# Optimization experiments

Measured on AMD Instinct MI355X. Metric: run time of the kernel, lower is better.

## Reference

```python
import math
import jax, jax.numpy as jnp
from jax import lax
import numpy as np

D_MODEL = 1024
BATCH = 16
SEQ = 256
DEPTH = 2
DEC_BATCH = 2
DEC_SEQ = 1024
PAST_LEN = 512

GRID_W = 64
HEAD_DIM = 64
MIX_A = D_MODEL // 2
MIX_B = D_MODEL // 4
MIX_C = D_MODEL - MIX_A - MIX_B
N_HEADS_A = MIX_A // (2 * HEAD_DIM)
KEY_DIM_B = HEAD_DIM
VAL_DIM_B = HEAD_DIM
N_HEADS_B = MIX_B // VAL_DIM_B
N_HEADS_C = MIX_C // HEAD_DIM
N_KV_C = N_HEADS_C // 2
GQA_GROUP = N_HEADS_C // N_KV_C
D_FF = 4 * D_MODEL
Q_BLOCK = 128
CHUNK = 64
ROPE_THETA = 10000.0
ROPE_AXIS_PAIRS = HEAD_DIM // 4
ALPHA = (2 * DEPTH) ** 0.25
BETA = (8 * DEPTH) ** -0.25
LN_EPS = 1e-6
RMS_EPS = 1e-6
F_MIN = 1e-6
PROJ_SIZES = (MIX_A, MIX_A, MIX_A,
              N_HEADS_B * KEY_DIM_B, N_HEADS_B * KEY_DIM_B,
              N_HEADS_B * KEY_DIM_B,
              N_HEADS_B * VAL_DIM_B, N_HEADS_B * VAL_DIM_B,
              MIX_C, N_KV_C * HEAD_DIM, N_KV_C * HEAD_DIM)
N_IN = sum(PROJ_SIZES)


def _layernorm(x, g, b):
    xf = x.astype(jnp.float32)
    mu = jnp.mean(xf, axis=-1, keepdims=True)
    var = jnp.mean(jnp.square(xf - mu), axis=-1, keepdims=True)
    return ((xf - mu) * lax.rsqrt(var + LN_EPS)).astype(x.dtype) * g + b


def _rmsnorm(x, g):
    xf = x.astype(jnp.float32)
    y = xf * lax.rsqrt(jnp.mean(jnp.square(xf), axis=-1, keepdims=True) + RMS_EPS)
    return y.astype(x.dtype) * g


def _axial_rope_tables(n_tokens):
    rows = n_tokens // GRID_W
    row = jnp.repeat(jnp.arange(rows, dtype=jnp.float32), GRID_W)
    col = (jnp.arange(rows * GRID_W) % GRID_W).astype(jnp.float32)
    inv = ROPE_THETA ** (-jnp.arange(ROPE_AXIS_PAIRS, dtype=jnp.float32) / ROPE_AXIS_PAIRS)
    ang = jnp.concatenate([row[:, None] * inv, col[:, None] * inv], axis=-1)
    return jnp.cos(ang), jnp.sin(ang)


def _apply_rope(x, cos, sin):
    shp = x.shape
    bshape = (1, cos.shape[0]) + (1,) * (x.ndim - 3) + (cos.shape[1],)
    c, s = cos.reshape(bshape), sin.reshape(bshape)
    xf = x.astype(jnp.float32).reshape(shp[:-1] + (HEAD_DIM // 2, 2))
    x1, x2 = xf[..., 0], xf[..., 1]
    out = jnp.stack([x1 * c - x2 * s, x1 * s + x2 * c], axis=-1)
    return out.reshape(shp).astype(x.dtype)


def _query_block_sweep(fn, q):
    B, T = q.shape[:2]
    nb = T // Q_BLOCK
    qb = jnp.moveaxis(q.reshape((B, nb, Q_BLOCK) + q.shape[2:]), 1, 0)
    out = jnp.moveaxis(lax.map(fn, qb), 0, 1)
    return out.reshape((B, T) + out.shape[3:])


def _diff_attn_block(qb, k, v, lam):
    s = jnp.einsum('bqhmd,bkhmd->bhmqk', qb, k).astype(jnp.float32) * HEAD_DIM ** -0.5
    p = jax.nn.softmax(s, axis=-1)
    w = p[:, :, 0] - lam * p[:, :, 1]
    return jnp.einsum('bhqk,bkhe->bqhe', w.astype(v.dtype), v)


def _gqa_block(qb, k, v):
    s = jnp.einsum('bqngd,bknd->bngqk', qb, k).astype(jnp.float32) * HEAD_DIM ** -0.5
    p = jax.nn.softmax(s, axis=-1).astype(v.dtype)
    return jnp.einsum('bngqk,bknd->bqngd', p, v)


def _log_forget(x, lb):
    lb = lb.astype(jnp.float32)
    f = lb + (1.0 - lb) * jax.nn.sigmoid(x.astype(jnp.float32))
    return jnp.log(jnp.maximum(f, F_MIN))


def _hgrn2_scan(q, k, v, g, s0):
    B, T, H, DK = q.shape
    DV = v.shape[-1]
    nc = T // CHUNK

    def chunks(a):
        a = a.astype(jnp.float32).reshape((B, nc, CHUNK) + a.shape[2:])
        return jnp.moveaxis(a, 1, 0)

    causal = jnp.tril(jnp.ones((CHUNK, CHUNK), dtype=bool))[None, :, :, None, None]

    def step(S, xs):
        qc, kc, vc, gc = xs
        b = jnp.cumsum(gc, axis=1)
        o_inter = jnp.einsum('bthk,bhkv->bthv', qc * jnp.exp(b), S)
        diff = b[:, :, None] - b[:, None, :]
        decay = jnp.where(causal, jnp.exp(jnp.where(causal, diff, 0.0)), 0.0)
        attn = jnp.einsum('bthk,bshk,btshk->bths', qc, kc, decay)
        o_intra = jnp.einsum('bths,bshv->bthv', attn, vc)
        b_end = b[:, -1]
        S = jnp.exp(b_end)[..., None] * S + jnp.einsum(
            'bshk,bshv->bhkv', kc * jnp.exp(b_end[:, None] - b), vc)
        return S, o_inter + o_intra

    s_fin, o = lax.scan(step, s0.astype(jnp.float32), (chunks(q), chunks(k), chunks(v), chunks(g)))
    return jnp.moveaxis(o, 0, 1).reshape(B, T, H, DV), s_fin


def _token_mixer(h, lp, li, rope, ctx):
    B, T, _ = h.shape
    z = h @ lp['w_in']
    qa, ka, va, qb, fb_f, fb_b, ib, gb, qc, kc, vc = jnp.split(
        z, np.cumsum(PROJ_SIZES)[:-1].tolist(), axis=-1)
    qa = qa.reshape(B, T, N_HEADS_A, 2, HEAD_DIM)
    ka = ka.reshape(B, T, N_HEADS_A, 2, HEAD_DIM)
    va = va.reshape(B, T, N_HEADS_A, 2 * HEAD_DIM)
    qc = _rmsnorm(qc.reshape(B, T, N_HEADS_C, HEAD_DIM), lp['qnorm_g'])
    kc = _rmsnorm(kc.reshape(B, T, N_KV_C, HEAD_DIM), lp['knorm_g'])
    vc = vc.reshape(B, T, N_KV_C, HEAD_DIM)
    if ctx is None:
        ka_all, va_all, kc_all, vc_all = ka, va, kc, vc
        s0_f = s0_b = jnp.zeros((B, N_HEADS_B, KEY_DIM_B, VAL_DIM_B), jnp.float32)
    else:
        cos, sin = rope
        qa = _apply_rope(qa, cos, sin)
        qc = _apply_rope(qc, cos, sin)
        ka_all = jnp.concatenate([_apply_rope(ka, cos, sin), ctx[0]], axis=1)
        va_all = jnp.concatenate([va, ctx[1]], axis=1)
        kc_all = jnp.concatenate([_apply_rope(kc, cos, sin), ctx[2]], axis=1)
        vc_all = jnp.concatenate([vc, ctx[3]], axis=1)
        s0_f, s0_b = ctx[4], ctx[5]

    lam_init = 0.8 - 0.6 * math.exp(-0.3 * li)
    lam = (jnp.exp(jnp.sum(lp['lam_q1'].astype(jnp.float32) * lp['lam_k1'].astype(jnp.float32)))
           - jnp.exp(jnp.sum(lp['lam_q2'].astype(jnp.float32) * lp['lam_k2'].astype(jnp.float32)))
           + lam_init)
    oa = _query_block_sweep(lambda q: _diff_attn_block(q, ka_all, va_all, lam), qa)
    oa = _rmsnorm(oa, lp['subln_g']) * (1.0 - lam_init)

    g_f = _log_forget(fb_f, lp['lb_fwd']).reshape(B, T, N_HEADS_B, KEY_DIM_B)
    g_b = _log_forget(fb_b, lp['lb_bwd']).reshape(B, T, N_HEADS_B, KEY_DIM_B)
    qb = jax.nn.silu(qb).reshape(B, T, N_HEADS_B, KEY_DIM_B)
    vb = ib.reshape(B, T, N_HEADS_B, VAL_DIM_B)
    flip = lambda a: jnp.flip(a, axis=1)
    o_f, s_f = _hgrn2_scan(qb, -jnp.expm1(g_f), vb, g_f, s0_f)
    o_b, s_b = _hgrn2_scan(flip(qb), -jnp.expm1(flip(g_b)), flip(vb), flip(g_b), s0_b)
    ob = (o_f + flip(o_b)).astype(h.dtype)
    ob = _rmsnorm(ob, lp['gnorm_g']) * jax.nn.silu(gb.reshape(B, T, N_HEADS_B, VAL_DIM_B))

    oc = _query_block_sweep(lambda q: _gqa_block(q, kc_all, vc_all),
                            qc.reshape(B, T, N_KV_C, GQA_GROUP, HEAD_DIM))

    mixed = jnp.concatenate([oa.reshape(B, T, MIX_A), ob.reshape(B, T, MIX_B),
                             oc.reshape(B, T, MIX_C)], axis=-1)
    own = (ka, va, kc, vc, s_f.astype(h.dtype), s_b.astype(h.dtype))
    return mixed @ lp['w_out'], own


def _layer(x, mod, lp, li, rope, ctx):
    sh1, sc1, g1, sh2, sc2, g2 = jnp.split(mod, 6, axis=-1)
    m, own = _token_mixer(x * (1.0 + sc1) + sh1, lp, li, rope, ctx)
    x = _layernorm(ALPHA * x + g1 * m, lp['ln1_g'], lp['ln1_b'])
    hid = jnp.square(jax.nn.relu((x * (1.0 + sc2) + sh2) @ lp['w_ff1']))
    x = _layernorm(ALPHA * x + g2 * (hid @ lp['w_ff2']), lp['ln2_g'], lp['ln2_b'])
    return x, own


def setup_inputs(seed: int = 0) -> dict:
    key = jax.random.key(seed)
    ks = jax.random.split(key, 32)
    f32 = jnp.float32
    nrm = lambda k, shape, s=1.0: s * jax.random.normal(k, shape, f32)
    return {
        'x_prompt': nrm(ks[0], (BATCH, SEQ, D_MODEL)),
        'x_sample': nrm(ks[1], (DEC_BATCH, DEC_SEQ, D_MODEL)),
        'cache_a_k': nrm(ks[2], (DEC_BATCH, DEPTH, PAST_LEN, N_HEADS_A, 2, HEAD_DIM)),
        'cache_a_v': nrm(ks[3], (DEC_BATCH, DEPTH, PAST_LEN, N_HEADS_A, 2 * HEAD_DIM)),
        'cache_c_k': nrm(ks[4], (DEC_BATCH, DEPTH, PAST_LEN, N_KV_C, HEAD_DIM)),
        'cache_c_v': nrm(ks[5], (DEC_BATCH, DEPTH, PAST_LEN, N_KV_C, HEAD_DIM)),
        'state_b_fwd': nrm(ks[6], (DEC_BATCH, DEPTH, N_HEADS_B, KEY_DIM_B, VAL_DIM_B)),
        'state_b_bwd': nrm(ks[7], (DEC_BATCH, DEPTH, N_HEADS_B, KEY_DIM_B, VAL_DIM_B)),
        'c': nrm(ks[8], (DEC_BATCH, D_MODEL)),
        'c_ctx': nrm(ks[9], (D_MODEL,)),
        'w_ada': nrm(ks[10], (DEPTH, D_MODEL, 6 * D_MODEL), 0.5 * D_MODEL ** -0.5),
        'b_ada': nrm(ks[11], (DEPTH, 6 * D_MODEL), 0.02),
        'w_in': nrm(ks[12], (DEPTH, D_MODEL, N_IN), D_MODEL ** -0.5),
        'w_out': nrm(ks[13], (DEPTH, MIX_A + MIX_B + MIX_C, D_MODEL), BETA * (MIX_A + MIX_B + MIX_C) ** -0.5),
        'lam_q1': nrm(ks[14], (DEPTH, HEAD_DIM), 0.1),
        'lam_k1': nrm(ks[15], (DEPTH, HEAD_DIM), 0.1),
        'lam_q2': nrm(ks[16], (DEPTH, HEAD_DIM), 0.1),
        'lam_k2': nrm(ks[17], (DEPTH, HEAD_DIM), 0.1),
        'subln_g': 1.0 + nrm(ks[18], (DEPTH, 2 * HEAD_DIM), 0.02),
        'lb_logits_fwd': nrm(ks[19], (DEPTH, N_HEADS_B * KEY_DIM_B), 0.5),
        'lb_logits_bwd': nrm(ks[20], (DEPTH, N_HEADS_B * KEY_DIM_B), 0.5),
        'gnorm_g': 1.0 + nrm(ks[21], (DEPTH, VAL_DIM_B), 0.02),
        'qnorm_g': 1.0 + nrm(ks[22], (DEPTH, HEAD_DIM), 0.02),
        'knorm_g': 1.0 + nrm(ks[23], (DEPTH, HEAD_DIM), 0.02),
        'ln1_g': 1.0 + nrm(ks[24], (DEPTH, D_MODEL), 0.02),
        'ln1_b': nrm(ks[25], (DEPTH, D_MODEL), 0.02),
        'ln2_g': 1.0 + nrm(ks[26], (DEPTH, D_MODEL), 0.02),
        'ln2_b': nrm(ks[27], (DEPTH, D_MODEL), 0.02),
        'w_ff1': nrm(ks[28], (DEPTH, D_MODEL, D_FF), D_MODEL ** -0.5),
        'w_ff2': nrm(ks[29], (DEPTH, D_FF, D_MODEL), BETA * D_FF ** -0.5),
    }


def reference(x_prompt, x_sample, cache_a_k, cache_a_v, cache_c_k, cache_c_v, state_b_fwd,
              state_b_bwd, c, c_ctx, w_ada, b_ada, w_in, w_out, lam_q1, lam_k1, lam_q2, lam_k2,
              subln_g, lb_logits_fwd, lb_logits_bwd, gnorm_g, qnorm_g, knorm_g, ln1_g, ln1_b,
              ln2_g, ln2_b, w_ff1, w_ff2):
    sm_f = jax.nn.softmax(lb_logits_fwd.astype(jnp.float32), axis=0)
    sm_b = jax.nn.softmax(lb_logits_bwd.astype(jnp.float32), axis=0)
# ... rest of the reference not shown
```

## Files before the change

### kernel.hip

```cpp
#include <hip/hip_runtime.h>
#include <hip/hip_cooperative_groups.h>
#include <stdint.h>
#include <stdio.h>
namespace cg = cooperative_groups;

#ifndef MULTI_LAUNCH
#define MULTI_LAUNCH 0
#endif

#define DI __device__ __forceinline__
typedef unsigned short u16;
using bf16x8 = __attribute__((ext_vector_type(8))) short;
using f32x4 = __attribute__((ext_vector_type(4))) float;
typedef __bf16 bf2_t __attribute__((ext_vector_type(2)));
typedef float f2_t __attribute__((ext_vector_type(2)));
typedef unsigned u32x4 __attribute__((ext_vector_type(4)));
typedef unsigned u32x2 __attribute__((ext_vector_type(2)));

constexpr int D = 1024, NTOK = 6144, NCTX = 4096, NIN = 3328, DFF = 4096;
constexpr float ALPHA = 1.41421356237309515f;
constexpr float LOG2E = 1.44269504088896341f;
constexpr int LDS_BYTES = 75776;
constexpr int NPHASE = 18;

// ... 17 lines not shown
constexpr size_t O_DEC = O_KV + (size_t)768 * 4096 * 4;
constexpr size_t O_MIXED = O_DEC + (size_t)768 * 64 * 4;
constexpr size_t O_XPRE1 = O_MIXED + (size_t)NTOK * 1024 * 2;
constexpr size_t O_ST1 = O_XPRE1 + (size_t)NTOK * 1024 * 4;
constexpr size_t O_XPRE2 = O_ST1 + (size_t)NTOK * 32 * 4;
constexpr size_t O_ST2 = O_XPRE2 + (size_t)NTOK * 1024 * 4;
constexpr size_t O_ABF = O_ST2 + (size_t)NTOK * 32 * 4;
constexpr size_t O_HQ = O_ABF + (size_t)NTOK * 1024 * 2;
constexpr size_t O_HGF = O_HQ + (size_t)NTOK * 256 * 4;
constexpr size_t O_HGB = O_HGF + (size_t)NTOK * 256 * 4;
constexpr size_t O_HI = O_HGB + (size_t)NTOK * 256 * 4;
constexpr size_t O_HSG = O_HI + (size_t)NTOK * 256 * 4;
constexpr size_t O_OI = O_HSG + (size_t)NTOK * 256 * 4;
constexpr size_t O_QE = O_OI + (size_t)2 * NTOK * 256 * 4;
constexpr size_t O_END1 = O_QE + (size_t)2 * NTOK * 256 * 4;
constexpr size_t O_HID = O_HQ;
constexpr size_t O_END2 = O_HID + (size_t)NTOK * 4096 * 2;
static_assert(O_END2 <= O_END1, "HID alias must fit");
static_assert(O_END1 <= (size_t)256 * 1024 * 1024, "workspace too big");

constexpr size_t OUT_YP = 0, OUT_YS = 4194304, OUT_AK = 6291456, OUT_AV = 10485760, OUT_CK = 14680064,
                 OUT_CV = 15728640, OUT_SF = 16777216, OUT_SB = 17301504;

struct P {
  const float* in[30];
  float* out;
  char* ws;
};

DI unsigned pack2(float a, float b) {
  f2_t v = {a, b};
  bf2_t r = __builtin_convertvector(v, bf2_t);
  return __builtin_bit_cast(unsigned, r);
}
DI u16 f2bf(float x) { return (u16)(pack2(x, 0.f) & 0xffffu); }
DI float ex2(float x) { return __builtin_amdgcn_exp2f(x); }
DI float siluf(float x) { return x / (1.f + expf(-x)); }
DI float shx(float v, int m) { return __shfl_xor(v, m, 64); }
DI float red16(float x) {
  x += __builtin_bit_cast(float, __builtin_amdgcn_update_dpp(0, __builtin_bit_cast(int, x), 0xB1, 0xF, 0xF, true));
  x += __builtin_bit_cast(float, __builtin_amdgcn_update_dpp(0, __builtin_bit_cast(int, x), 0x4E, 0xF, 0xF, true));
  x += __builtin_bit_cast(float, __builtin_amdgcn_update_dpp(0, __builtin_bit_cast(int, x), 0x141, 0xF, 0xF, true));
  x += __builtin_bit_cast(float, __builtin_amdgcn_update_dpp(0, __builtin_bit_cast(int, x), 0x140, 0xF, 0xF, true));
  return x;
}
DI float xor1(float x) { return __builtin_bit_cast(float, __builtin_amdgcn_update_dpp(0, __builtin_bit_cast(int, x), 0xB1, 0xF, 0xF, true)); }
DI int ltid() { int t = threadIdx.x; asm volatile("" : "+v"(t)); return t; }
#define MFMA16(a, b, c) __builtin_amdgcn_mfma_f32_16x16x32_bf16((a), (b), (c), 0, 0, 0)

DI void p0_mod(const P& p, int item, char* smem) {
  float* ssilu = (float*)smem;
  float* red = ssilu + 3072;
  const int tid = ltid();
  __syncthreads();
  for (int i = tid; i < 3072; i += 256) {
    int w = i >> 10, k = i & 1023;
    float v = (w == 0) ? p.in[9][k] : p.in[8][(w - 1) * 1024 + k];
    ssilu[i] = siluf(v);
  }
  __syncthreads();
  const int li = item / 96, j0 = (item % 96) * 64;
  const int c4 = tid & 15, kp = tid >> 4;
  const float* W = p.in[10] + (size_t)li * 1024 * 6144 + j0 + c4 * 4;
  float4 a0 = {0, 0, 0, 0}, a1 = a0, a2 = a0;
#pragma unroll 16
  for (int kk = 0; kk < 64; ++kk) {
    int k = kp * 64 + kk;
    float4 w4 = *(const float4*)(W + (size_t)k * 6144);
    float s0 = ssilu[k], s1 = ssilu[1024 + k], s2 = ssilu[2048 + k];
    a0.x += s0 * w4.x; a0.y += s0 * w4.y; a0.z += s0 * w4.z; a0.w += s0 * w4.w;
    a1.x += s1 * w4.x; a1.y += s1 * w4.y; a1.z += s1 * w4.z; a1.w += s1 * w4.w;
    a2.x += s2 * w4.x; a2.y += s2 * w4.y; a2.z += s2 * w4.z; a2.w += s2 * w4.w;
  }
  *(float4*)(red + (kp * 3 + 0) * 64 + c4 * 4) = a0;
  *(float4*)(red + (kp * 3 + 1) * 64 + c4 * 4) = a1;
  *(float4*)(red + (kp * 3 + 2) * 64 + c4 * 4) = a2;
  __syncthreads();
  if (tid < 192) {
    int w = tid >> 6, c = tid & 63;
    float s = p.in[11][li * 6144 + j0 + c];
    for (int q = 0; q < 16; ++q) s += red[(q * 3 + w) * 64 + c];
    ((float*)(p.ws + O_MODS))[(li * 3 + w) * 6144 + j0 + c] = s;
  }
}

DI void p0_rope(const P& p, int item) {
  float* R = (float*)(p.ws + O_ROPE);
  for (int i = ltid(); i < 4096; i += 256) {
    int idx = item * 4096 + i;
    int t = idx >> 5, pp = idx & 31;
    float inv = powf(10000.f, -(float)(pp & 15) / 16.f);
    float pos = (pp < 16) ? (float)(t >> 6) : (float)(t & 63);
    float ang = pos * inv;
    R[idx * 2] = cosf(ang);
    R[idx * 2 + 1] = sinf(ang);
  }
}

DI void p0_copyk(const P& p, int item, bool isA) {
  const int W = isA ? 512 : 128;
  const float* src = isA ? p.in[2] : p.in[4];
  u16* dst = (u16*)(p.ws + (isA ? O_KALAT : O_KCLAT));
  for (int i = 0; i < 4; ++i) {
    size_t e = (size_t)item * 4096 + (size_t)(ltid() + 256 * i) * 4;
    float4 v = *(const float4*)(src + e);
    int c = (int)(e % W);
    size_t r = e / W;
    int pp = (int)(r % 512);
    int bl = (int)(r / 512);
    int b = bl >> 1, li = bl & 1;
    uint2 o;
    o.x = pack2(v.x, v.y);
    o.y = pack2(v.z, v.w);
    *(uint2*)(dst + ((size_t)((li * 2 + b) * 1536 + 1024 + pp)) * W + c) = o;
  }
}

struct TDesc { const float* src; int sstride; u16* dst; int dstride; };

DI TDesc tdesc(const P& p, int t) {
  constexpr int T_IN = 1664, T_OUT = 512, T_FF1 = 2048, T_FF2 = 2048, T_AV = 256;
  TDesc d;
  if (t < T_IN) {
    int li = t / 832, r = t % 832, kt = r / 52, nt = r % 52;
    d.src = p.in[12] + (size_t)li * 1024 * NIN + (size_t)(kt * 64) * NIN + nt * 64; d.sstride = NIN;
    d.dst = (u16*)(p.ws + O_WTIN) + (size_t)li * NIN * 1024 + (size_t)(nt * 64) * 1024 + kt * 64; d.dstride = 1024;
  } else if ((t -= T_IN) < T_OUT) {
    int li = t / 256, r = t % 256, kt = r / 16, nt = r % 16;
    d.src = p.in[13] + (size_t)li * 1024 * 1024 + (size_t)(kt * 64) * 1024 + nt * 64; d.sstride = 1024;
    d.dst = (u16*)(p.ws + O_WTOUT) + (size_t)li * 1024 * 1024 + (size_t)(nt * 64) * 1024 + kt * 64; d.dstride = 1024;
  } else if ((t -= T_OUT) < T_FF1) {
    int li = t / 1024, r = t % 1024, kt = r / 64, nt = r % 64;
    d.src = p.in[28] + (size_t)li * 1024 * DFF + (size_t)(kt * 64) * DFF + nt * 64; d.sstride = DFF;
    d.dst = (u16*)(p.ws + O_WTFF1) + (size_t)li * DFF * 1024 + (size_t)(nt * 64) * 1024 + kt * 64; d.dstride = 1024;
  } else if ((t -= T_FF1) < T_FF2) {
    int li = t / 1024, r = t % 1024, kt = r / 16, nt = r % 16;
    d.src = p.in[29] + (size_t)li * DFF * 1024 + (size_t)(kt * 64) * 1024 + nt * 64; d.sstride = 1024;
    d.dst = (u16*)(p.ws + O_WTFF2) + (size_t)li * 1024 * DFF + (size_t)(nt * 64) * DFF + kt * 64; d.dstride = DFF;
  } else if ((t -= T_FF2) < T_AV) {
    int bl = t / 64, r = t % 64, pt = r / 8, ct = r % 8;
    int b = bl >> 1, li = bl & 1;
    d.src = p.in[3] + ((size_t)bl * 512 + pt * 64) * 512 + ct * 64; d.sstride = 512;
    d.dst = (u16*)(p.ws + O_VTALAT) + ((size_t)(li * 2 + b) * 512 + ct * 64) * 1536 + 1024 + pt * 64; d.dstride = 1536;
  } else {
    t -= T_AV;
    int bl = t / 16, r = t % 16, pt = r / 2, ct = r % 2;
    int b = bl >> 1, li = bl & 1;
    d.src = p.in[5] + ((size_t)bl * 512 + pt * 64) * 128 + ct * 64; d.sstride = 128;
    d.dst = (u16*)(p.ws + O_VTCLAT) + ((size_t)(li * 2 + b) * 128 + ct * 64) * 1536 + 1024 + pt * 64; d.dstride = 1536;
  }
  return d;
}

DI void phase0(const P& p, char* smem) {
  constexpr int N_MOD = 192, N_ROPE = 8, N_AK = 256, N_CK = 64;
  constexpr int B_ROPE = N_MOD, B_AK = B_ROPE + N_ROPE, B_CK = B_AK + N_AK, B_T = B_CK + N_CK;
  constexpr int NTILES = 1664 + 512 + 2048 + 2048 + 256 + 64;
  for (int it = blockIdx.x; it < B_T; it += gridDim.x) {
    if (it < B_ROPE) p0_mod(p, it, smem);
    else if (it < B_AK) p0_rope(p, it - B_ROPE);
    else if (it < B_CK) p0_copyk(p, it - B_AK, true);
    else p0_copyk(p, it - B_CK, false);
  }
  float* tl = (float*)smem;
  const int tid = ltid();
  const int lr = tid >> 4, lc4 = tid & 15;
  const int c = tid >> 2, rs = tid & 3;
  int t = blockIdx.x;
  f32x4 v[4];
  TDesc cur;
  if (t < NTILES) {
    cur = tdesc(p, t);
#pragma unroll
    for (int i = 0; i < 4; ++i) v[i] = *(const f32x4*)(cur.src + (size_t)(lr + 16 * i) * cur.sstride + lc4 * 4);
  }
  while (t < NTILES) {
    __syncthreads();
#pragma unroll
    for (int i = 0; i < 4; ++i) {
      float* q = tl + (lr + 16 * i) * 65 + lc4 * 4;
      q[0] = v[i].x; q[1] = v[i].y; q[2] = v[i].z; q[3] = v[i].w;
    }
    const int tn = t + gridDim.x;
    TDesc nxt = cur;
    if (tn < NTILES) {
      nxt = tdesc(p, tn);
#pragma unroll
      for (int i = 0; i < 4; ++i) v[i] = *(const f32x4*)(nxt.src + (size_t)(lr + 16 * i) * nxt.sstride + lc4 * 4);
    }
    __syncthreads();
    u32x4 o0, o1;
    {
      const float* q = tl + (rs * 16) * 65 + c;
      o0.x = pack2(q[0 * 65], q[1 * 65]);   o0.y = pack2(q[2 * 65], q[3 * 65]);
      o0.z = pack2(q[4 * 65], q[5 * 65]);   o0.w = pack2(q[6 * 65], q[7 * 65]);
      o1.x = pack2(q[8 * 65], q[9 * 65]);   o1.y = pack2(q[10 * 65], q[11 * 65]);
      o1.z = pack2(q[12 * 65], q[13 * 65]); o1.w = pack2(q[14 * 65], q[15 * 65]);
    }
    u32x4* dp = (u32x4*)(cur.dst + (size_t)c * cur.dstride + rs * 16);
    dp[0] = o0;
    dp[1] = o1;
    cur = nxt;
    t = tn;
  }
}

struct GA {
  const float* alo;
  const float* ahi;
  const float* stats;
  const float* lng;
  const float* lnb;
  const float* mods;
  int sc_off, sh_off;
  const u16* a16;
  const u16* bt;
  int K, N;
  float* xout;
  float* sout;
  u16* hid;
};

DI void epi_inproj(const P& p, int li, f32x4 (&acc)[4][4], int R0, int C0);


template <int EPI, int MI = 4>
DI void gemm_tile(const P& p, const GA& g, int li, int m0, int n0, char* smem, u32x4 (&ra0)[4], u32x4 (&rb0)[4],
                  u32x4 (&ra1)[4], u32x4 (&rb1)[4], bool primed, int nm0, int nn0) {
  static_assert(MI == 4 || EPI == 1, "only the residual epilogue supports 96-row tiles");
  constexpr int WM = MI * 16;
  const int tid = ltid(), lane = tid & 63, wid = tid >> 6, wr = wid >> 1, wc = wid & 1;
  const int l16 = lane & 15, q4 = lane >> 4;
  u16* sA0 = (u16*)smem;
  u16* sB0 = sA0 + 128 * 72;
  u16* sA1 = sB0 + 128 * 72;
  u16* sB1 = sA1 + 128 * 72;
  float2* sStat = (float2*)(smem + 73728);
  const int K = g.K;
  const int rtype = (m0 < NCTX) ? 0 : 1 + ((m0 - NCTX) >> 10);
  const float* modv = g.mods + rtype * 6144;
  const float* fsrc = (m0 < NCTX) ? g.alo + (size_t)m0 * 1024 : g.ahi + (size_t)(m0 - NCTX) * 1024;

  if (!primed) {
    const unsigned goff_ = (unsigned)(tid >> 3) * (unsigned)g.K + (unsigned)(tid & 7) * 8u;
    const u16* ab_ = g.a16 + (size_t)m0 * g.K;
    const u16* bb_ = g.bt + (size_t)n0 * g.K;
#pragma unroll
    for (int i = 0; i < 4; ++i) {
      if (i < MI) ra0[i] = *(const u32x4*)(ab_ + (size_t)(32 * i) * g.K + goff_);
      rb0[i] = *(const u32x4*)(bb_ + (size_t)(32 * i) * g.K + goff_);
    }
    __builtin_amdgcn_sched_barrier(0);
#pragma unroll
    for (int i = 0; i < 4; ++i) {
      if (i < MI) ra1[i] = *(const u32x4*)(ab_ + (size_t)(32 * i) * g.K + 64 + goff_);
      rb1[i] = *(const u32x4*)(bb_ + (size_t)(32 * i) * g.K + 64 + goff_);
    }
    __builtin_amdgcn_sched_barrier(0);
  }
  __syncthreads();
  if constexpr (EPI == 1 || EPI == 3) {
    if (g.stats != nullptr && tid < 2 * WM) {
      const float4* sp = (const float4*)(g.stats + (size_t)(m0 + tid) * 32);
      float s1 = 0.f, s2 = 0.f;
#pragma unroll
      for (int i = 0; i < 8; ++i) {
        float4 v = sp[i];
        s1 += v.x + v.z;
        s2 += v.y + v.w;
      }
      float mu = s1 * (1.f / 1024.f);
      float var = s2 * (1.f / 1024.f) - mu * mu;
      sStat[tid] = make_float2(mu, rsqrtf(fmaxf(var, 0.f) + 1e-6f));
    }
  }

  f32x4 acc[MI][4];
#pragma unroll
  for (int i = 0; i < MI; ++i)
#pragma unroll
    for (int j = 0; j < 4; ++j) acc[i][j] = f32x4{0.f, 0.f, 0.f, 0.f};

  const unsigned goff = (unsigned)(tid >> 3) * (unsigned)K + (unsigned)(tid & 7) * 8u;
  const unsigned loff = (unsigned)(tid >> 3) * 72u + (unsigned)(tid & 7) * 8u;
  const u16* abase = g.a16 + (size_t)m0 * K;
  const u16* bbase = g.bt + (size_t)n0 * K;
#define GLOAD(RA, RB, KT)                                                        \
  _Pragma("unroll") for (int i = 0; i < 4; ++i) {                                \
    if (i < MI) RA[i] = *(const u32x4*)(abase + (size_t)(32 * i) * K + (KT) * 64 + goff); \
    RB[i] = *(const u32x4*)(bbase + (size_t)(32 * i) * K + (KT) * 64 + goff);    \
  }
#define LSTORE(SA, SB, RA, RB)                                                   \
  _Pragma("unroll") for (int i = 0; i < 4; ++i) {                                \
    if (i < MI) *(u32x4*)(SA + 32 * i * 72 + loff) = RA[i];                      \
    *(u32x4*)(SB + 32 * i * 72 + loff) = RB[i];                                  \
  }
#define COMPUTE(SA, SB)                                                          \
  _Pragma("unroll") for (int s = 0; s < 2; ++s) {                                \
    bf16x8 af[MI], bfr[4];                                                       \
    _Pragma("unroll") for (int i = 0; i < 4; ++i) {                              \
      if (i < MI) af[i] = *(const bf16x8*)(SA + (wr * WM + i * 16 + l16) * 72 + s * 32 + q4 * 8);  \
      bfr[i] = *(const bf16x8*)(SB + (wc * 64 + i * 16 + l16) * 72 + s * 32 + q4 * 8); \
    }                                                                            \
    __builtin_amdgcn_s_setprio(1);                                               \
    _Pragma("unroll") for (int i = 0; i < MI; ++i)                               \
      _Pragma("unroll") for (int j = 0; j < 4; ++j) acc[i][j] = MFMA16(af[i], bfr[j], acc[i][j]); \
    __builtin_amdgcn_s_setprio(0);                                               \
    __builtin_amdgcn_sched_barrier(0);                                           \
  }

  const int nk = K >> 6;
#define SB0 __builtin_amdgcn_sched_barrier(0)
  LSTORE(sA0, sB0, ra0, rb0);
  SB0;
  GLOAD(ra0, rb0, 2);
  SB0;
  __syncthreads();
#pragma unroll 1
  for (int kt = 0; kt < nk - 4; kt += 2) {
    SB0;
    LSTORE(sA1, sB1, ra1, rb1);
    SB0;
    GLOAD(ra1, rb1, kt + 3);
    SB0;
    COMPUTE(sA0, sB0);
    __syncthreads();
    SB0;
    LSTORE(sA0, sB0, ra0, rb0);
    SB0;
    GLOAD(ra0, rb0, kt + 4);
    SB0;
    COMPUTE(sA1, sB1);
    __syncthreads();
  }
  SB0;
  LSTORE(sA1, sB1, ra1, rb1);
  SB0;
  GLOAD(ra1, rb1, nk - 1);
  SB0;
  COMPUTE(sA0, sB0);
  __syncthreads();
  const u16* nabase = g.a16 + (size_t)nm0 * K;
  const u16* nbbase = g.bt + (size_t)nn0 * K;
  SB0;
  LSTORE(sA0, sB0, ra0, rb0);
  SB0;
  _Pragma("unroll") for (int i = 0; i < 4; ++i) {
    if (i < MI) ra0[i] = *(const u32x4*)(nabase + (size_t)(32 * i) * K + goff);
    rb0[i] = *(const u32x4*)(nbbase + (size_t)(32 * i) * K + goff);
  }
  SB0;
  COMPUTE(sA1, sB1);
  __syncthreads();
  SB0;
  LSTORE(sA1, sB1, ra1, rb1);
  SB0;
// ... 845 lines not shown
      }
    }
  }
  const float* OI0 = (const float*)(p.ws + O_OI);
  const float* OI1 = OI0 + (size_t)NTOK * 256;
  const float* HSG = (const float*)(p.ws + O_HSG);
  u16* mixed = (u16*)(p.ws + O_MIXED);
  float gn[4];
#pragma unroll
  for (int vt = 0; vt < 4; ++vt) gn[vt] = p.in[21][li * 64 + vt * 16 + l16];
  float oi[4][4], sgv[4][4];
#pragma unroll
  for (int r = 0; r < 4; ++r) {
    const size_t off = (size_t)(row0 + 16 * w + q4 * 4 + r) * 256 + h * 64 + l16;
#pragma unroll
    for (int vt = 0; vt < 4; ++vt) {
      oi[r][vt] = OI0[off + vt * 16] + OI1[off + vt * 16];
      sgv[r][vt] = HSG[off + vt * 16];
    }
  }
#pragma unroll
  for (int r = 0; r < 4; ++r) {
    const int row = row0 + 16 * w + q4 * 4 + r;
    float val[4];
    float ss = 0.f;
#pragma unroll
    for (int vt = 0; vt < 4; ++vt) {
      val[vt] = oc[vt][r] + oi[r][vt];
      ss += val[vt] * val[vt];
    }
    ss = red16(ss);
    const float rs = rsqrtf(ss * (1.f / 64.f) + 1e-6f);
#pragma unroll
    for (int vt = 0; vt < 4; ++vt)
      mixed[(size_t)row * 1024 + 512 + h * 64 + vt * 16 + l16] = f2bf(val[vt] * rs * gn[vt] * sgv[r][vt]);
  }
}

DI void ln_apply(const P& p, const float* lo, const float* hi, const float* stats, const float* lng, const float* lnb,
                 const float* mods, int sc_off, int sh_off) {
  const int lane = ltid() & 63, wid = ltid() >> 6;
  u16* dst = (u16*)(p.ws + O_ABF);
  for (int it = blockIdx.x; it < NTOK / 4; it += gridDim.x) {
    const int row = it * 4 + wid;
    float mu = 0.f, rs = 1.f;
    if (stats != nullptr) {
      float s1 = 0.f, s2 = 0.f;
      if (lane < 16) {
        float2 v = *(const float2*)(stats + (size_t)row * 32 + lane * 2);
        s1 = v.x;
        s2 = v.y;
      }
#pragma unroll
      for (int s = 1; s < 16; s <<= 1) { s1 += shx(s1, s); s2 += shx(s2, s); }
      s1 = __shfl(s1, 0, 64);
      s2 = __shfl(s2, 0, 64);
      mu = s1 * (1.f / 1024.f);
      rs = rsqrtf(fmaxf(s2 * (1.f / 1024.f) - mu * mu, 0.f) + 1e-6f);
    }
    const float* x = row < NCTX ? lo + (size_t)row * 1024 : hi + (size_t)(row - NCTX) * 1024;
    const int rtype = row < NCTX ? 0 : 1 + ((row - NCTX) >> 10);
    const float* mv = mods + rtype * 6144;
    f32x4 xv[4], scv[4], shv[4], ggv[4], bbv[4];
#pragma unroll
    for (int i = 0; i < 4; ++i) {
      const int c = (lane + 64 * i) * 4;
      xv[i] = *(const f32x4*)(x + c);
      scv[i] = *(const f32x4*)(mv + sc_off + c);
      shv[i] = *(const f32x4*)(mv + sh_off + c);
      if (stats != nullptr) {
        ggv[i] = *(const f32x4*)(lng + c);
        bbv[i] = *(const f32x4*)(lnb + c);
      }
    }
#pragma unroll
    for (int i = 0; i < 4; ++i) {
      const int c = (lane + 64 * i) * 4;
      f32x4 v = xv[i];
      f32x4 sc = scv[i] + 1.f;
      f32x4 sh = shv[i];
      if (stats != nullptr) v = (v - mu) * rs * ggv[i] + bbv[i];
      v = v * sc + sh;
      u32x2 o;
      o.x = pack2(v.x, v.y);
      o.y = pack2(v.z, v.w);
      *(u32x2*)(dst + (size_t)row * 1024 + c) = o;
    }
  }
}

DI void final_ln(const P& p) {
  const int lane = ltid() & 63, wid = ltid() >> 6;
  const float* X = (const float*)(p.ws + O_XPRE2);
  const float* ST = (const float*)(p.ws + O_ST2);
  const float* g = p.in[26] + 1024;
  const float* bb = p.in[27] + 1024;
  for (int it = blockIdx.x; it < NTOK / 4; it += gridDim.x) {
    int row = it * 4 + wid;
    float s1 = 0.f, s2 = 0.f;
    if (lane < 16) {
      float2 v = *(const float2*)(ST + (size_t)row * 32 + lane * 2);
      s1 = v.x;
      s2 = v.y;
    }
#pragma unroll
    for (int s = 1; s < 16; s <<= 1) { s1 += shx(s1, s); s2 += shx(s2, s); }
    s1 = __shfl(s1, 0, 64);
    s2 = __shfl(s2, 0, 64);
    float mu = s1 * (1.f / 1024.f);
    float rs = rsqrtf(fmaxf(s2 * (1.f / 1024.f) - mu * mu, 0.f) + 1e-6f);
    float* out = p.out + (row < NCTX ? OUT_YP + (size_t)row * 1024 : OUT_YS + (size_t)(row - NCTX) * 1024);
    float4 xv[4], gv[4], bv[4];
#pragma unroll
    for (int i = 0; i < 4; ++i) {
      int c = (lane + 64 * i) * 4;
      xv[i] = *(const float4*)(X + (size_t)row * 1024 + c);
      gv[i] = *(const float4*)(g + c);
      bv[i] = *(const float4*)(bb + c);
    }
#pragma unroll
    for (int i = 0; i < 4; ++i) {
      int c = (lane + 64 * i) * 4;
      float4 x = xv[i];
      float4 gg = gv[i];
      float4 b4 = bv[i];
      *(float4*)(out + c) = make_float4((x.x - mu) * rs * gg.x + b4.x, (x.y - mu) * rs * gg.y + b4.y,
                                         (x.z - mu) * rs * gg.z + b4.z, (x.w - mu) * rs * gg.w + b4.w);
    }
  }
}

DI void run_phase(const P& p, int ph, char* smem, int sub = 0) {
  if (ph == 0) { phase0(p, smem); return; }
  if (ph == NPHASE - 1) { final_ln(p); return; }
  const int li = (ph - 1) >> 3, s = (ph - 1) & 7;
  float* XPRE1 = (float*)(p.ws + O_XPRE1);
  float* XPRE2 = (float*)(p.ws + O_XPRE2);
  float* ST1 = (float*)(p.ws + O_ST1);
  float* ST2 = (float*)(p.ws + O_ST2);
  GA g;
  g.mods = (const float*)(p.ws + O_MODS) + li * 3 * 6144;
  g.a16 = (const u16*)(p.ws + O_ABF); g.xout = nullptr; g.sout = nullptr; g.hid = nullptr;
  g.alo = nullptr; g.ahi = nullptr; g.stats = nullptr; g.lng = nullptr; g.lnb = nullptr; g.sc_off = 0; g.sh_off = 0;
  const float* xin_lo = li == 0 ? p.in[0] : XPRE2;
  const float* xin_hi = li == 0 ? p.in[1] : XPRE2 + (size_t)NCTX * 1024;
  const float* xin_st = li == 0 ? nullptr : ST2;
  const float* xin_g = p.in[26] + (li == 0 ? 0 : (li - 1) * 1024);
  const float* xin_b = p.in[27] + (li == 0 ? 0 : (li - 1) * 1024);
  if (s == 0) {
    ln_apply(p, xin_lo, xin_hi, xin_st, xin_g, xin_b, g.mods, 1024, 0);
  } else if (s == 1) {
    g.bt = (const u16*)(p.ws + O_WTIN) + (size_t)li * NIN * D; g.K = D; g.N = NIN;
    gemm_phase<0>(p, g, li, smem);
  } else if (s == 2) {
    if (gridDim.x == 512 && sub == 0) {
      const int b = blockIdx.x;
      if (b < 128) {
        attnA_item(p, li, b, smem);
      } else if (b < 192) {
        attnC_item(p, li, b - 128, smem);
        h1_item(p, b - 128, smem);
      } else {
        const int j = b - 192;
        h1_item(p, 64 + j, smem);
        h1_item(p, 64 + 320 + j, smem);
        if (j < 64) h1_item(p, 64 + 640 + j, smem);
        else attnA_item(p, li, 128 + (j - 64), smem);
      }
    } else {
      const int it_lo = sub == 2 ? 128 : (sub == 3 ? 192 : (sub == 4 ? 960 : 0)), it_hi = sub == 1 ? 128 : (sub == 2 ? 192 : (sub == 3 ? 960 : 1216));
      for (int it = it_lo + blockIdx.x; it < it_hi; it += gridDim.x) {
        if (it >= 192 && it < 960) h1_item(p, it - 192, smem);
        else if (it >= 128 && it < 192) attnC_item(p, li, it - 128, smem);
        else attnA_item(p, li, it < 128 ? it : it - 832, smem);
      }
    }
  } else if (s == 3) {
    for (int it = blockIdx.x; it < 512; it += gridDim.x) {
      if (it < 384) h2_item(p, li, it, smem);
      else attnC_item(p, li, it - 384 + 64, smem);
    }
  } else if (s == 4) {
    g.alo = xin_lo; g.ahi = xin_hi; g.stats = xin_st; g.lng = xin_g; g.lnb = xin_b;
    g.sc_off = 2048;
    g.a16 = (const u16*)(p.ws + O_MIXED);
    g.bt = (const u16*)(p.ws + O_WTOUT) + (size_t)li * D * D; g.K = D; g.N = D;
    g.xout = XPRE1; g.sout = ST1;
    gemm_phase<1, 3>(p, g, li, smem);
  } else if (s == 5) {
    ln_apply(p, XPRE1, XPRE1 + (size_t)NCTX * 1024, ST1, p.in[24] + li * 1024, p.in[25] + li * 1024, g.mods, 4096, 3072);
  } else if (s == 6) {
    g.bt = (const u16*)(p.ws + O_WTFF1) + (size_t)li * DFF * D; g.K = D; g.N = DFF;
    g.hid = (u16*)(p.ws + O_HID);
    gemm_phase<2>(p, g, li, smem);
  } else {
    g.alo = XPRE1; g.ahi = XPRE1 + (size_t)NCTX * 1024; g.stats = ST1; g.lng = p.in[24] + li * 1024; g.lnb = p.in[25] + li * 1024;
    g.sc_off = 5120;
    g.a16 = (const u16*)(p.ws + O_HID);
    g.bt = (const u16*)(p.ws + O_WTFF2) + (size_t)li * D * DFF; g.K = DFF; g.N = D;
    g.xout = XPRE2; g.sout = ST2;
    gemm_phase<1, 3>(p, g, li, smem);
  }
}

#define XB_TMO      128
#define XB_XCNT(j)  (256  + 64 * (j))
#define XB_XSUB(j)  (1280 + 64 * (j))
#define XB_XGEN(j)  (2304 + 64 * (j))
#define XB_TOP      3328
#define XB_TOPGEN   3392
#define XCD_BAR_WORDS 3456
#define XB_SPIN_CAP (1u << 20)
#define LAS __attribute__((address_space(3)))
DI unsigned xb_ld(unsigned* p) { return __hip_atomic_load(p, __ATOMIC_RELAXED, __HIP_MEMORY_SCOPE_AGENT); }
DI unsigned xb_add(unsigned* p, unsigned v) { return __hip_atomic_fetch_add(p, v, __ATOMIC_RELAXED, __HIP_MEMORY_SCOPE_AGENT); }
DI unsigned xb_xcc_id() { return (unsigned)__builtin_amdgcn_s_getreg((3 << 11) | 20) & 0xFu; }
#define XB_SPIN(cond, bar) do { unsigned _sp = 0; while (cond) { __builtin_amdgcn_s_sleep(1); \
    if ((++_sp & 255u) == 0u) { if (xb_ld(&(bar)[XB_TMO])) break; if (_sp > XB_SPIN_CAP) { atomicAdd(&(bar)[XB_TMO], 1u); break; } } } } while (0)
struct XcdBarrier { unsigned* bar; unsigned x; volatile LAS unsigned* st; };
DI XcdBarrier xcd_barrier_post(unsigned* bar, volatile LAS unsigned* st) {
  XcdBarrier b; b.bar = bar; b.x = xb_xcc_id(); b.st = st;
  if (threadIdx.x == 0) (void)xb_add(&bar[XB_XCNT(b.x)], 1u);
  return b;
}
DI void xcd_barrier_complete(unsigned* bar, unsigned x, unsigned& nloc, unsigned& nx) {
  const unsigned G = gridDim.x * gridDim.y * gridDim.z;
  unsigned sum, cnt, mine, sp = 0u;
  for (;;) {
    sum = 0u; cnt = 0u; mine = 0u;
#pragma unroll
    for (unsigned j = 0; j < 16; ++j) { const unsigned c = xb_ld(&bar[XB_XCNT(j)]); sum += c; cnt += (c > 0u) ? 1u : 0u; mine = (j == x) ? c : mine; }
    if (sum == G) break;
    __builtin_amdgcn_s_sleep(1);
    if ((++sp & 255u) == 0u) { if (xb_ld(&bar[XB_TMO])) break; if (sp > XB_SPIN_CAP) { atomicAdd(&bar[XB_TMO], 1u); break; } }
  }
  nloc = mine > 0u ? mine : 1u; nx = cnt > 0u ? cnt : 1u;
}
DI void xcd_barrier(const XcdBarrier& b) {
  asm volatile("s_waitcnt vmcnt(0)" ::: "memory");
  __syncthreads();
  if (threadIdx.x == 0) {
    unsigned* bar = b.bar;
    __builtin_amdgcn_s_waitcnt(0);
    unsigned nloc = b.st[0], nx = b.st[1];
    if (nloc == 0u) { xcd_barrier_complete(bar, b.x, nloc, nx); b.st[0] = nloc; b.st[1] = nx; }
    const unsigned old = xb_add(&bar[XB_XSUB(b.x)], 1u);
    const unsigned gen = old / nloc;
    if (old + 1u == (gen + 1u) * nloc) {
      __builtin_amdgcn_fence(__ATOMIC_RELEASE, "agent");
      asm volatile("s_waitcnt vmcnt(0)" ::: "memory");
      const unsigned og = xb_add(&bar[XB_TOP], 1u);
      const unsigned tg = og / nx;
      if (og + 1u == (tg + 1u) * nx) xb_add(&bar[XB_TOPGEN], 1u);
      else XB_SPIN(xb_ld(&bar[XB_TOPGEN]) == tg, bar);
      __builtin_amdgcn_fence(__ATOMIC_ACQUIRE, "agent");
      xb_add(&bar[XB_XGEN(b.x)], 1u);
      asm volatile("s_waitcnt vmcnt(0)" ::: "memory");
    } else {
      XB_SPIN(xb_ld(&bar[XB_XGEN(b.x)]) == gen, bar);
      __builtin_amdgcn_fence(__ATOMIC_ACQUIRE, "agent");
      asm volatile("s_waitcnt vmcnt(0)" ::: "memory");
    }
  }
  __syncthreads();
}
constexpr size_t O_BAR = O_END1;
static_assert(O_BAR + XCD_BAR_WORDS * 4 <= (size_t)256 * 1024 * 1024, "barrier words must fit");

#if !MULTI_LAUNCH
__global__ void __launch_bounds__(256, 2) mega_kernel(P p) {
  extern __shared__ __attribute__((aligned(16))) char smem[];
  cg::grid_group grid = cg::this_grid();
  if (p.ws == nullptr) grid.sync();
  if (threadIdx.x == 0) *(uint4*)(smem + LDS_BYTES - 16) = make_uint4(0u, 0u, 0u, 0u);
  __syncthreads();
  XcdBarrier xb = xcd_barrier_post((unsigned*)(p.ws + O_BAR), (volatile LAS unsigned*)(smem + LDS_BYTES - 16));
  run_phase(p, 0, smem); xcd_barrier(xb);
  run_phase(p, 1, smem); xcd_barrier(xb);
  run_phase(p, 2, smem); xcd_barrier(xb);
  run_phase(p, 3, smem); xcd_barrier(xb);
  run_phase(p, 4, smem); xcd_barrier(xb);
  run_phase(p, 5, smem); xcd_barrier(xb);
  run_phase(p, 6, smem); xcd_barrier(xb);
  run_phase(p, 7, smem); xcd_barrier(xb);
  run_phase(p, 8, smem); xcd_barrier(xb);
  run_phase(p, 9, smem); xcd_barrier(xb);
  run_phase(p, 10, smem); xcd_barrier(xb);
  run_phase(p, 11, smem); xcd_barrier(xb);
  run_phase(p, 12, smem); xcd_barrier(xb);
  run_phase(p, 13, smem); xcd_barrier(xb);
  run_phase(p, 14, smem); xcd_barrier(xb);
  run_phase(p, 15, smem); xcd_barrier(xb);
  run_phase(p, 16, smem); xcd_barrier(xb);
  run_phase(p, 17, smem);
}
#define MAIN_KERNEL mega_kernel
#else
template <int PH>
__global__ void __launch_bounds__(256, 2) phase_kernel(P p, int sub) {
  extern __shared__ __attribute__((aligned(16))) char smem[];
  run_phase(p, PH, smem, sub);
}
typedef void (*phase_fn)(P, int);
static phase_fn phase_table[NPHASE] = {phase_kernel<0>, phase_kernel<1>, phase_kernel<2>, phase_kernel<3>, phase_kernel<4>, phase_kernel<5>,
                                       phase_kernel<6>, phase_kernel<7>, phase_kernel<8>, phase_kernel<9>, phase_kernel<10>, phase_kernel<11>,
                                       phase_kernel<12>, phase_kernel<13>, phase_kernel<14>, phase_kernel<15>, phase_kernel<16>, phase_kernel<17>};
// ... 37 lines not shown
```

Before: 850.9 us.

## Defer part of weight transposes into idle blocks of layer-0 input GEMM phase

Splits the phase-0 weight transpose/convert work into two sets. One set is still done in phase 0, with blocks that already ran the mod/rope/copy items given fewer transpose tiles. The other set, tiles presumably needed only by later stages, is moved into the layer-0 input-projection GEMM phase and run by blocks that have no GEMM tile. The aim is to shorten phase 0 and use idle blocks in the GEMM phase. It relies on the deferred tiles not being read before that phase ends, and the index map and busy-block arithmetic are tied to a 512-block grid.

```diff
diff --git a/kernel.hip b/kernel.hip
--- a/kernel.hip
+++ b/kernel.hip
@@ -193,6 +193,66 @@
   return d;
 }
 
+constexpr int NT_P0 = 832 + 256 + 1024 + 1024 + 320;
+constexpr int NT_DEF = 832 + 256 + 1024 + 1024;
+DI int tmap(int k, bool deferred) {
+  if (!deferred) {
+    if (k < 832) return k;
+    if (k < 1088) return 1664 + (k - 832);
+    if (k < 2112) return 2176 + (k - 1088);
+    if (k < 3136) return 4224 + (k - 2112);
+    return 6272 + (k - 3136);
+  }
+  if (k < 832) return 832 + k;
+  if (k < 1088) return 1920 + (k - 832);
+  if (k < 2112) return 3200 + (k - 1088);
+  return 5248 + (k - 2112);
+}
+DI void run_transposes(const P& p, char* smem, int first, int step, bool deferred, int count_override = -1) {
+  const int count = count_override >= 0 ? count_override : (deferred ? NT_DEF : NT_P0);
+  float* tl = (float*)smem;
+  const int tid = ltid();
+  const int lr = tid >> 4, lc4 = tid & 15;
+  const int c = tid >> 2, rs = tid & 3;
+  int t = first;
+  f32x4 v[4];
+  TDesc cur;
+  if (t < count) {
+    cur = tdesc(p, tmap(t, deferred));
+#pragma unroll
+    for (int i = 0; i < 4; ++i) v[i] = *(const f32x4*)(cur.src + (size_t)(lr + 16 * i) * cur.sstride + lc4 * 4);
+  }
+  while (t < count) {
+    __syncthreads();
+#pragma unroll
+    for (int i = 0; i < 4; ++i) {
+      float* q = tl + (lr + 16 * i) * 65 + lc4 * 4;
+      q[0] = v[i].x; q[1] = v[i].y; q[2] = v[i].z; q[3] = v[i].w;
+    }
+    const int tn = t + step;
+    TDesc nxt = cur;
+    if (tn < count) {
+      nxt = tdesc(p, tmap(tn, deferred));
+#pragma unroll
+      for (int i = 0; i < 4; ++i) v[i] = *(const f32x4*)(nxt.src + (size_t)(lr + 16 * i) * nxt.sstride + lc4 * 4);
+    }
+    __syncthreads();
+    u32x4 o0, o1;
+    {
+      const float* q = tl + (rs * 16) * 65 + c;
+      o0.x = pack2(q[0 * 65], q[1 * 65]);   o0.y = pack2(q[2 * 65], q[3 * 65]);
+      o0.z = pack2(q[4 * 65], q[5 * 65]);   o0.w = pack2(q[6 * 65], q[7 * 65]);
+      o1.x = pack2(q[8 * 65], q[9 * 65]);   o1.y = pack2(q[10 * 65], q[11 * 65]);
+      o1.z = pack2(q[12 * 65], q[13 * 65]); o1.w = pack2(q[14 * 65], q[15 * 65]);
+    }
+    u32x4* dp = (u32x4*)(cur.dst + (size_t)c * cur.dstride + rs * 16);
+    dp[0] = o0;
+    dp[1] = o1;
+    cur = nxt;
+    t = tn;
+  }
+}
+
 DI void phase0(const P& p, char* smem) {
   constexpr int N_MOD = 192, N_ROPE = 8, N_AK = 256, N_CK = 64;
   constexpr int B_ROPE = N_MOD, B_AK = B_ROPE + N_ROPE, B_CK = B_AK + N_AK, B_T = B_CK + N_CK;
@@ -203,46 +263,11 @@
     else if (it < B_CK) p0_copyk(p, it - B_AK, true);
     else p0_copyk(p, it - B_CK, false);
   }
-  float* tl = (float*)smem;
-  const int tid = ltid();
-  const int lr = tid >> 4, lc4 = tid & 15;
-  const int c = tid >> 2, rs = tid & 3;
-  int t = blockIdx.x;
-  f32x4 v[4];
-  TDesc cur;
-  if (t < NTILES) {
-    cur = tdesc(p, t);
-#pragma unroll
-    for (int i = 0; i < 4; ++i) v[i] = *(const f32x4*)(cur.src + (size_t)(lr + 16 * i) * cur.sstride + lc4 * 4);
-  }
-  while (t < NTILES) {
-    __syncthreads();
-#pragma unroll
-    for (int i = 0; i < 4; ++i) {
-      float* q = tl + (lr + 16 * i) * 65 + lc4 * 4;
-      q[0] = v[i].x; q[1] = v[i].y; q[2] = v[i].z; q[3] = v[i].w;
-    }
-    const int tn = t + gridDim.x;
-    TDesc nxt = cur;
-    if (tn < NTILES) {
-      nxt = tdesc(p, tn);
-#pragma unroll
-      for (int i = 0; i < 4; ++i) v[i] = *(const f32x4*)(nxt.src + (size_t)(lr + 16 * i) * nxt.sstride + lc4 * 4);
-    }
-    __syncthreads();
-    u32x4 o0, o1;
-    {
-      const float* q = tl + (rs * 16) * 65 + c;
-      o0.x = pack2(q[0 * 65], q[1 * 65]);   o0.y = pack2(q[2 * 65], q[3 * 65]);
-      o0.z = pack2(q[4 * 65], q[5 * 65]);   o0.w = pack2(q[6 * 65], q[7 * 65]);
-      o1.x = pack2(q[8 * 65], q[9 * 65]);   o1.y = pack2(q[10 * 65], q[11 * 65]);
-      o1.z = pack2(q[12 * 65], q[13 * 65]); o1.w = pack2(q[14 * 65], q[15 * 65]);
-    }
-    u32x4* dp = (u32x4*)(cur.dst + (size_t)c * cur.dstride + rs * 16);
-    dp[0] = o0;
-    dp[1] = o1;
-    cur = nxt;
-    t = tn;
+  if (gridDim.x == 512) {
+    if (blockIdx.x >= 192) run_transposes(p, smem, blockIdx.x - 192, 320, false, 960);
+    run_transposes(p, smem, 960 + blockIdx.x, 512, false);
+  } else {
+    run_transposes(p, smem, blockIdx.x, gridDim.x, false);
   }
 }
 
@@ -1394,6 +1419,12 @@
   } else if (s == 1) {
     g.bt = (const u16*)(p.ws + O_WTIN) + (size_t)li * NIN * D; g.K = D; g.N = NIN;
     gemm_phase<0>(p, g, li, smem);
+    if (li == 0) {
+      const int xcd = blockIdx.x & 7, lb = blockIdx.x >> 3, nlb = gridDim.x >> 3;
+      const int busy = 6 * (NIN >> 7) - 2 * nlb;
+      if (nlb == 64 && lb >= busy) run_transposes(p, smem, (lb - busy) * 8 + xcd, (nlb - busy) * 8, true);
+      else if (nlb != 64) run_transposes(p, smem, blockIdx.x, gridDim.x, true);
+    }
   } else if (s == 2) {
     if (gridDim.x == 512 && sub == 0) {
       const int b = blockIdx.x;
```

New measurement: 842.4 us. No clear change (-1.0%).
